# Kernel tuning notes

Measured on AMD Instinct MI355X. Metric: run time of the kernel, lower is better.

Reference implementation:

```python
"""Two layers of a chunk-causal hybrid streaming encoder (Hymba-style parallel head groups),
run for a group of first-chunk requests and a group of later-chunk requests with shared weights.

Layer (pre-RMSNorm, plain residual adds, macaron):
  h = x + 1/2 * SwiGLU_1(RMSNorm(x))
  h = h + W_out [ A(xn) | B(xn) | C(xn) ],  xn = RMSNorm(h), all groups read xn through ONE W_in
  h = h + 1/2 * SwiGLU_2(RMSNorm(h))
final RMSNorm after the last layer.
  A: short gated conv     y = B_g * dwconv3(C_g * h)            (768 ch, 8 groups of 96)
  B: Conformer conv       GLU -> causal dwconv31 (+bias) -> LayerNorm -> swish   (768 ch, 8 groups of 96)
  C: multi-scale pooling  trailing means over 2/4/8/16 frames minus token, per-group linear, per-channel scale
                          (512 ch, 4 groups of 128)
  The final pointwise maps of A and B are the corresponding row blocks of the shared W_out.

Inputs:
  x_prompt      (BATCH, SEQ, D_MODEL)        positions 0..SEQ-1, no history
  x_sample      (DEC_BATCH, DEC_SEQ, D_MODEL) positions PAST_LEN..PAST_LEN+DEC_SEQ-1
  cache_conv_a  (DEPTH, DEC_BATCH, 2, D_A)   last 2 conv inputs (C_g*h) of mixer A
  cache_conv_b  (DEPTH, DEC_BATCH, 30, D_B)  last 30 GLU outputs of mixer B
  cache_pool    (DEPTH, DEC_BATCH, 15, D_C)  last 15 pooling inputs of mixer C
  then the weights.
Outputs (tuple):
  y_prompt (BATCH, SEQ, D_MODEL), y_sample (DEC_BATCH, DEC_SEQ, D_MODEL),
  new_conv_a_prompt (DEPTH, BATCH, 2, D_A), new_conv_b_prompt (DEPTH, BATCH, 30, D_B),
  new_pool_prompt (DEPTH, BATCH, 15, D_C),
  new_conv_a_sample (DEPTH, DEC_BATCH, 2, D_A), new_conv_b_sample (DEPTH, DEC_BATCH, 30, D_B),
  new_pool_sample (DEPTH, DEC_BATCH, 15, D_C)
"""
import jax, jax.numpy as jnp
from jax import lax
import numpy as np

D_MODEL = 2048
BATCH = 2
SEQ = 8192
DEPTH = 2
DEC_BATCH = 8
DEC_SEQ = 64
PAST_LEN = 1024

D_MIX = D_MODEL
D_A = 768
D_B = 768
D_C = 512
K_A = 3
K_B = 31
POOL_WINDOWS = (2, 4, 8, 16)
N_POOL_GROUPS = len(POOL_WINDOWS)
POOL_GROUP = D_C // N_POOL_GROUPS
POOL_PAD = max(POOL_WINDOWS) - 1
D_FF = 5632
D_IN = 3 * D_A + 2 * D_B + D_C
IN_SPLITS = tuple(np.cumsum([D_A, D_A, D_A, D_B, D_B])[:].tolist())
EPS = 1e-6


def _rms(x, g):
    x32 = x.astype(jnp.float32)
    y = x32 * lax.rsqrt(jnp.mean(x32 * x32, axis=-1, keepdims=True) + EPS)
    return (y * g.astype(jnp.float32)).astype(x.dtype)


def _layernorm(x, g, b):
    x32 = x.astype(jnp.float32)
    mu = jnp.mean(x32, axis=-1, keepdims=True)
    xc = x32 - mu
    var = jnp.mean(xc * xc, axis=-1, keepdims=True)
    y = xc * lax.rsqrt(var + EPS) * g.astype(jnp.float32) + b.astype(jnp.float32)
    return y.astype(x.dtype)


def _swiglu(x, wg, wu, wd):
    return (jax.nn.silu(x @ wg) * (x @ wu)) @ wd


def _causal_dwconv(buf, u, w):
    """buf (B, K-1, C) previous inputs, u (B, L, C), w (K, C) -> y (B, L, C), new buf (B, K-1, C)."""
    k, c = w.shape
    full = jnp.concatenate([buf.astype(u.dtype), u], axis=1)
    y = lax.conv_general_dilated(full, w[:, None, :].astype(u.dtype), window_strides=(1,),
                                 padding='VALID', dimension_numbers=('NWC', 'WIO', 'NWC'),
                                 feature_group_count=c)
    return y, full[:, full.shape[1] - (k - 1):]


def _pool_mixer(buf, u, pos0, pool_w, pool_scale):
    """Trailing multi-scale mean (cumulative-sum form) minus token, per-group linear, per-channel scale."""
    bsz, seq_len, _ = u.shape
    full = jnp.concatenate([buf.astype(u.dtype), u], axis=1)
    f32 = full.astype(jnp.float32)
    cs = jnp.concatenate([jnp.zeros((bsz, 1, D_C), jnp.float32), lax.cumsum(f32, axis=1)], axis=1)
    pos = pos0 + jnp.arange(seq_len)
    end = cs[:, POOL_PAD + 1:POOL_PAD + 1 + seq_len]
    means = []
    for g, w in enumerate(POOL_WINDOWS):
        sl = slice(g * POOL_GROUP, (g + 1) * POOL_GROUP)
        s = end[:, :, sl] - cs[:, POOL_PAD + 1 - w:POOL_PAD + 1 - w + seq_len, sl]
        cnt = jnp.minimum(pos + 1, w).astype(jnp.float32)[None, :, None]
        means.append(s / cnt)
    d = (jnp.concatenate(means, axis=-1) - u.astype(jnp.float32)).astype(u.dtype)
    d = d.reshape(bsz, seq_len, N_POOL_GROUPS, POOL_GROUP)
    y = jnp.einsum('blgc,gcd->blgd', d, pool_w).reshape(bsz, seq_len, D_C) * pool_scale
    return y, full[:, full.shape[1] - POOL_PAD:]


def _mixer(xn, buf_a, buf_b, buf_p, pos0, w_in, conv_a_w, conv_b_w, conv_b_bias,
           ln_b_gain, ln_b_bias, pool_w, pool_scale, w_out):
    z = xn @ w_in
    h_a, b_a, c_a, glu_a, glu_g, u_p = jnp.split(z, IN_SPLITS, axis=-1)
    conv_a, nbuf_a = _causal_dwconv(buf_a, c_a * h_a, conv_a_w)
    y_a = b_a * conv_a
    v = glu_a * jax.nn.sigmoid(glu_g)
    conv_b, nbuf_b = _causal_dwconv(buf_b, v, conv_b_w)
    y_b = jax.nn.silu(_layernorm(conv_b + conv_b_bias, ln_b_gain, ln_b_bias))
    y_c, nbuf_p = _pool_mixer(buf_p, u_p, pos0, pool_w, pool_scale)
    out = jnp.concatenate([y_a, y_b, y_c], axis=-1) @ w_out
    return out, nbuf_a, nbuf_b, nbuf_p


def _trunk(x, bufs_a, bufs_b, bufs_p, pos0, ffn1_norm, ffn1_wg, ffn1_wu, ffn1_wd, mix_norm, w_in,
           conv_a_w, conv_b_w, conv_b_bias, ln_b_gain, ln_b_bias, pool_w, pool_scale, w_out,
           ffn2_norm, ffn2_wg, ffn2_wu, ffn2_wd, final_norm):
    h = x
    new_a, new_b, new_p = [], [], []
    for l in range(DEPTH):
        h = h + 0.5 * _swiglu(_rms(h, ffn1_norm[l]), ffn1_wg[l], ffn1_wu[l], ffn1_wd[l])
        m, na, nb, npool = _mixer(_rms(h, mix_norm[l]), bufs_a[l], bufs_b[l], bufs_p[l], pos0,
                                  w_in[l], conv_a_w[l], conv_b_w[l], conv_b_bias[l],
                                  ln_b_gain[l], ln_b_bias[l], pool_w[l], pool_scale[l], w_out[l])
        h = h + m
        h = h + 0.5 * _swiglu(_rms(h, ffn2_norm[l]), ffn2_wg[l], ffn2_wu[l], ffn2_wd[l])
        new_a.append(na)
        new_b.append(nb)
        new_p.append(npool)
    return _rms(h, final_norm), jnp.stack(new_a), jnp.stack(new_b), jnp.stack(new_p)


def setup_inputs(seed: int = 0) -> dict:
    key = jax.random.key(seed)
    ks = jax.random.split(key, 32)
    f = jnp.float32
    nrm = lambda k, shape, s: jax.random.normal(k, shape, f) * s
    return {
        "x_prompt": nrm(ks[0], (BATCH, SEQ, D_MODEL), 1.0),
        "x_sample": nrm(ks[1], (DEC_BATCH, DEC_SEQ, D_MODEL), 1.0),
        "cache_conv_a": nrm(ks[2], (DEPTH, DEC_BATCH, K_A - 1, D_A), 1.0),
        "cache_conv_b": nrm(ks[3], (DEPTH, DEC_BATCH, K_B - 1, D_B), 1.0),
        "cache_pool": nrm(ks[4], (DEPTH, DEC_BATCH, POOL_PAD, D_C), 1.0),
        "ffn1_norm": 1.0 + nrm(ks[5], (DEPTH, D_MODEL), 0.01),
        "ffn1_wg": nrm(ks[6], (DEPTH, D_MODEL, D_FF), D_MODEL ** -0.5),
        "ffn1_wu": nrm(ks[7], (DEPTH, D_MODEL, D_FF), D_MODEL ** -0.5),
        "ffn1_wd": nrm(ks[8], (DEPTH, D_FF, D_MODEL), D_FF ** -0.5),
        "mix_norm": 1.0 + nrm(ks[9], (DEPTH, D_MODEL), 0.01),
        "w_in": nrm(ks[10], (DEPTH, D_MODEL, D_IN), D_MODEL ** -0.5),
        "conv_a_w": nrm(ks[11], (DEPTH, K_A, D_A), K_A ** -0.5),
        "conv_b_w": nrm(ks[12], (DEPTH, K_B, D_B), K_B ** -0.5),
        "conv_b_bias": nrm(ks[13], (DEPTH, D_B), 0.02),
        "ln_b_gain": 1.0 + nrm(ks[14], (DEPTH, D_B), 0.01),
        "ln_b_bias": nrm(ks[15], (DEPTH, D_B), 0.02),
        "pool_w": nrm(ks[16], (DEPTH, N_POOL_GROUPS, POOL_GROUP, POOL_GROUP), POOL_GROUP ** -0.5),
        "pool_scale": 1.0 + nrm(ks[17], (DEPTH, D_C), 0.1),
        "w_out": nrm(ks[18], (DEPTH, D_MIX, D_MODEL), D_MIX ** -0.5),
        "ffn2_norm": 1.0 + nrm(ks[19], (DEPTH, D_MODEL), 0.01),
        "ffn2_wg": nrm(ks[20], (DEPTH, D_MODEL, D_FF), D_MODEL ** -0.5),
        "ffn2_wu": nrm(ks[21], (DEPTH, D_MODEL, D_FF), D_MODEL ** -0.5),
        "ffn2_wd": nrm(ks[22], (DEPTH, D_FF, D_MODEL), D_FF ** -0.5),
        "final_norm": 1.0 + nrm(ks[23], (D_MODEL,), 0.01),
    }


def reference(x_prompt, x_sample, cache_conv_a, cache_conv_b, cache_pool, ffn1_norm, ffn1_wg,
              ffn1_wu, ffn1_wd, mix_norm, w_in, conv_a_w, conv_b_w, conv_b_bias, ln_b_gain,
              ln_b_bias, pool_w, pool_scale, w_out, ffn2_norm, ffn2_wg, ffn2_wu, ffn2_wd, final_norm):
    weights = (ffn1_norm, ffn1_wg, ffn1_wu, ffn1_wd, mix_norm, w_in, conv_a_w, conv_b_w, conv_b_bias,
               ln_b_gain, ln_b_bias, pool_w, pool_scale, w_out, ffn2_norm, ffn2_wg, ffn2_wu, ffn2_wd,
               final_norm)
    bp = x_prompt.shape[0]
    dt = x_prompt.dtype
    zero_a = jnp.zeros((DEPTH, bp, K_A - 1, D_A), dt)
    zero_b = jnp.zeros((DEPTH, bp, K_B - 1, D_B), dt)
    zero_p = jnp.zeros((DEPTH, bp, POOL_PAD, D_C), dt)
    y_prompt, new_a_p, new_b_p, new_pool_p = _trunk(x_prompt, zero_a, zero_b, zero_p, 0, *weights)
    y_sample, new_a_s, new_b_s, new_pool_s = _trunk(x_sample, cache_conv_a, cache_conv_b, cache_pool,
                                                     PAST_LEN, *weights)
    return (y_prompt, y_sample, new_a_p, new_b_p, new_pool_p, new_a_s, new_b_s, new_pool_s)
```

## Files before the change

kernel.hip:

```cpp
#include <hip/hip_runtime.h>
#include <hip/hip_cooperative_groups.h>
#include <cstdio>
#include <cstdint>
namespace cg = cooperative_groups;

#define LAS __attribute__((address_space(3)))
typedef unsigned short bf16_t;
typedef short bf16x8 __attribute__((ext_vector_type(8)));
typedef float f32x4 __attribute__((ext_vector_type(4)));
typedef float f32x2 __attribute__((ext_vector_type(2)));
typedef unsigned u32x4 __attribute__((ext_vector_type(4)));
typedef unsigned u32x2 __attribute__((ext_vector_type(2)));

constexpr int DM = 2048, DFF = 5632, DIN = 4352, DA = 768, DB = 768, DC = 512;
constexpr int MP = 16384, MS = 512, MT = MP + MS;
constexpr float EPS = 1e-6f;
constexpr size_t MiB = 1u << 20;
constexpr size_t WS_SS = 0, WS_W = 1 * MiB, W_LAYER = 157 * MiB;
constexpr size_t W_GU1 = 0, W_D1 = 44 * MiB, W_IN = 66 * MiB, W_OUT = 83 * MiB, W_GU2 = 91 * MiB, W_D2 = 135 * MiB;
constexpr size_t WS_HB = 315 * MiB, WS_ACT = 381 * MiB, WS_CAT = 563 * MiB, WS_SLAB = 629 * MiB, WS_SSP = 645 * MiB, WS_END = 648 * MiB;
constexpr int OFF_A_P = 34603008, OFF_B_P = OFF_A_P + 6144, OFF_P_P = OFF_B_P + 92160, OFF_A_S = OFF_P_P + 30720, OFF_B_S = OFF_A_S + 24576, OFF_P_S = OFF_B_S + 368640;
#ifndef REP_GU
#define REP_GU 1
#endif
// ... 259 lines not shown
        if constexpr (Epi::PREF) {
#pragma unroll
            for (int ai = 0; ai < 2; ++ai)
#pragma unroll
                for (int m = 0; m < 4; ++m) sv[ai * 4 + m] = *(const LAS float*)(lds + STAGE_BYTES + (ui & 1) * 1024 + 4 * (ai * HALF + wr * 64 + m * 16 + fr));
        }
        if constexpr (!Epi::AFTER_DRAIN) { E(acc, cur, wr, wc, fr, fq, sv); S.done(cur); }
        if (!has_next) break;
#pragma unroll
        for (int a = 0; a < 2; ++a)
#pragma unroll
            for (int b = 0; b < 2; ++b)
#pragma unroll
                for (int m = 0; m < 4; ++m)
#pragma unroll
                    for (int n = 0; n < 2; ++n) acc[a][b][m][n] = (f32x4){0.f, 0.f, 0.f, 0.f};
        cur = nxt; cA = nA; cB = nB; ++ui;
        PG8_SS_DMA(cur, ui & 1);
        if constexpr (ALIGN_EPI) { if (wr == 1) PG8_BAR; }
    }
    PG8_WAIT_V(0);
    if constexpr (!ALIGN_EPI) { if (wr == 0) PG8_BAR; }
    PG8_BAR;
#undef PG8_SS_DMA
#undef PG8_SA
#undef PG8_SB
#undef PG8_STAGE
#undef PG8_LDA
#undef PG8_LDB
#undef PG8_MMA
#undef PG8_WAIT_V
#undef PG8_WAIT_L
#undef PG8_BAR
#undef PG8_SCHED
}
}

struct Params { const float* in[24]; float* out; unsigned char* ws; };
enum { I_XP = 0, I_XS, I_CA, I_CB, I_CP, I_N1, I_WG1, I_WU1, I_WD1, I_NM, I_WIN, I_CAW, I_CBW, I_CBB, I_LNG, I_LNB, I_PW, I_PS, I_WOUT, I_N2, I_WG2, I_WU2, I_WD2, I_NF };

__device__ __forceinline__ void tr_item(const float* W, int N, const float* gk, bf16_t* WT, int ldk, int drow0, int k0, int n0, LAS float* scr, int lane) {
    const int l16 = lane & 15, kq = lane >> 4;
    f32x4 v[16];
#pragma unroll
    for (int i = 0; i < 16; ++i) v[i] = *(const f32x4*)(W + (size_t)(k0 + 4 * i + kq) * N + n0 + 4 * l16);
    if (gk) {
#pragma unroll
        for (int i = 0; i < 16; ++i) v[i] = v[i] * gk[k0 + 4 * i + kq]; }
#pragma unroll
    for (int i = 0; i < 16; ++i) { LAS float* d = scr + (4 * i + kq) * 65 + 4 * l16; d[0] = v[i][0]; d[1] = v[i][1]; d[2] = v[i][2]; d[3] = v[i][3]; }
    LDS_WAIT(); asm volatile("" ::: "memory");
    const int c = lane & 7;
#pragma unroll
    for (int j = 0; j < 8; ++j) { const int n = (lane >> 3) + 8 * j; const LAS float* s = scr + (8 * c) * 65 + n;
        u32x4 o; o.x = cvt_pk_bf16(s[0 * 65], s[1 * 65]); o.y = cvt_pk_bf16(s[2 * 65], s[3 * 65]); o.z = cvt_pk_bf16(s[4 * 65], s[5 * 65]); o.w = cvt_pk_bf16(s[6 * 65], s[7 * 65]);
        *(u32x4*)(WT + (size_t)(drow0 + n) * ldk + k0 + 8 * c) = o; }
    LDS_WAIT(); asm volatile("" ::: "memory");
}

__device__ __forceinline__ void prologue(const Params& p, LAS unsigned char* lds, int G) {
    const int tid = threadIdx.x, lane = tid & 63, wave = __builtin_amdgcn_readfirstlane(tid >> 6);
    const int gw = blockIdx.x * 8 + wave, NGW = G * 8;
    float* ss = (float*)(p.ws + WS_SS);
    for (int b = blockIdx.x; b < 256; b += G) {
        const int layer = b >> 7, g = (b >> 5) & 3, n0 = (b & 31) * 64;
        LAS float* Bs = (LAS float*)lds;
        LAS float* As = (LAS float*)(lds + 32768);
        const float* wo = p.in[I_WOUT] + (size_t)layer * DM * DM + (size_t)(1536 + g * 128) * DM + n0;
        const float* ps = p.in[I_PS] + layer * DC + g * 128;
        const float* pw = p.in[I_PW] + (size_t)(layer * 4 + g) * 128 * 128;
#pragma unroll
        for (int i = 0; i < 4; ++i) { const int e = (i * 512 + tid) * 4, d = e >> 6, n = e & 63; const f32x4 v = *(const f32x4*)(wo + (size_t)d * DM + n) * ps[d]; *(LAS f32x4*)(Bs + d * 64 + n) = v; }
#pragma unroll
        for (int i = 0; i < 8; ++i) { const int e = (i * 512 + tid) * 4, c = e >> 7, d = e & 127; const f32x4 v = *(const f32x4*)(pw + e); LAS float* dp = As + c * 129 + d; dp[0] = v[0]; dp[1] = v[1]; dp[2] = v[2]; dp[3] = v[3]; }
        __syncthreads();
        float a[16];
#pragma unroll
        for (int i = 0; i < 16; ++i) a[i] = 0.f;
        for (int d = 0; d < 128; ++d) { const float bv = Bs[d * 64 + lane];
#pragma unroll
            for (int i = 0; i < 16; ++i) a[i] += As[(wave * 16 + i) * 129 + d] * bv; }
        bf16_t* dst = (bf16_t*)(p.ws + WS_W + (size_t)layer * W_LAYER + W_OUT) + (size_t)(n0 + lane) * DM + 1536 + g * 128 + wave * 16;
        u32x4 o0, o1;
        o0.x = cvt_pk_bf16(a[0], a[1]); o0.y = cvt_pk_bf16(a[2], a[3]); o0.z = cvt_pk_bf16(a[4], a[5]); o0.w = cvt_pk_bf16(a[6], a[7]);
        o1.x = cvt_pk_bf16(a[8], a[9]); o1.y = cvt_pk_bf16(a[10], a[11]); o1.z = cvt_pk_bf16(a[12], a[13]); o1.w = cvt_pk_bf16(a[14], a[15]);
        *(u32x4*)dst = o0; *(u32x4*)(dst + 8) = o1;
        __syncthreads();
    }
    LAS float* scr = (LAS float*)(lds + wave * 16640);
    constexpr int PER_LAYER = 2816 * 6 + 2176 + 768;
#pragma unroll 1
    for (int it = gw; it < 2 * PER_LAYER; it += NGW) {
        const int layer = it >= PER_LAYER ? 1 : 0; int r = it - layer * PER_LAYER;
        unsigned char* wl = p.ws + WS_W + (size_t)layer * W_LAYER;
        const float* W; const float* gk = nullptr; bf16_t* WT; int N, ldk, nnb, kind = 0;
        if (r < 2816) { W = p.in[I_WG1] + (size_t)layer * DM * DFF; gk = p.in[I_N1] + layer * DM; WT = (bf16_t*)(wl + W_GU1); N = DFF; ldk = DM; nnb = 88; kind = 1; }
        else if ((r -= 2816) < 2816) { W = p.in[I_WU1] + (size_t)layer * DM * DFF; gk = p.in[I_N1] + layer * DM; WT = (bf16_t*)(wl + W_GU1); N = DFF; ldk = DM; nnb = 88; kind = 2; }
        else if ((r -= 2816) < 2816) { W = p.in[I_WD1] + (size_t)layer * DFF * DM; WT = (bf16_t*)(wl + W_D1); N = DM; ldk = DFF; nnb = 32; }
        else if ((r -= 2816) < 2176) { W = p.in[I_WIN] + (size_t)layer * DM * DIN; gk = p.in[I_NM] + layer * DM; WT = (bf16_t*)(wl + W_IN); N = DIN; ldk = DM; nnb = 68; }
        else if ((r -= 2176) < 768) { W = p.in[I_WOUT] + (size_t)layer * DM * DM; WT = (bf16_t*)(wl + W_OUT); N = DM; ldk = DM; nnb = 32; }
        else if ((r -= 768) < 2816) { W = p.in[I_WG2] + (size_t)layer * DM * DFF; gk = p.in[I_N2] + layer * DM; WT = (bf16_t*)(wl + W_GU2); N = DFF; ldk = DM; nnb = 88; kind = 1; }
        else if ((r -= 2816) < 2816) { W = p.in[I_WU2] + (size_t)layer * DM * DFF; gk = p.in[I_N2] + layer * DM; WT = (bf16_t*)(wl + W_GU2); N = DFF; ldk = DM; nnb = 88; kind = 2; }
        else { r -= 2816; W = p.in[I_WD2] + (size_t)layer * DFF * DM; WT = (bf16_t*)(wl + W_D2); N = DM; ldk = DFF; nnb = 32; }
        const int kb = r / nnb, nb = r - kb * nnb, k0 = kb * 64, n0 = nb * 64;
        const int drow0 = kind ? ((n0 >> 7) * 256 + (kind - 1) * 128 + (n0 & 127)) : n0;
        tr_item(W, N, gk, WT, ldk, drow0, k0, n0, scr, lane);
    }
    bf16_t* hb = (bf16_t*)(p.ws + WS_HB);
    for (int m = gw; m < MT; m += NGW) {
        const float* xr = (m < MP) ? p.in[I_XP] + (size_t)m * DM : p.in[I_XS] + (size_t)(m - MP) * DM;
        float s = 0.f;
#pragma unroll
        for (int j = 0; j < 4; ++j) { const f32x4 v0 = *(const f32x4*)(xr + j * 512 + lane * 8), v1 = *(const f32x4*)(xr + j * 512 + lane * 8 + 4);
            s += (v0[0] * v0[0] + v0[1] * v0[1]) + (v0[2] * v0[2] + v0[3] * v0[3]) + (v1[0] * v1[0] + v1[1] * v1[1]) + (v1[2] * v1[2] + v1[3] * v1[3]);
            u32x4 w; w.x = cvt_pk_bf16(v0[0], v0[1]); w.y = cvt_pk_bf16(v0[2], v0[3]); w.z = cvt_pk_bf16(v1[0], v1[1]); w.w = cvt_pk_bf16(v1[2], v1[3]);
            *(u32x4*)(hb + (size_t)m * DM + j * 512 + lane * 8) = w; }
        s = wave_sum(s);
        if (lane == 0) ss[m] = s;
    }
}

__device__ __forceinline__ void ld8_bf16(const bf16_t* p, float (&v)[8]) {
    const u32x4 w = *(const u32x4*)p;
    v[0] = bf_lo(w.x); v[1] = bf_hi(w.x); v[2] = bf_lo(w.y); v[3] = bf_hi(w.y); v[4] = bf_lo(w.z); v[5] = bf_hi(w.z); v[6] = bf_lo(w.w); v[7] = bf_hi(w.w);
}
__device__ __forceinline__ void ld8_f32(const float* p, float (&v)[8]) {
    const f32x4 a = *(const f32x4*)p, b = *(const f32x4*)(p + 4);
    v[0] = a[0]; v[1] = a[1]; v[2] = a[2]; v[3] = a[3]; v[4] = b[0]; v[5] = b[1]; v[6] = b[2]; v[7] = b[3];
}
__device__ __forceinline__ void st8_f32(float* p, const float (&v)[8]) {
    *(f32x4*)p = (f32x4){v[0], v[1], v[2], v[3]}; *(f32x4*)(p + 4) = (f32x4){v[4], v[5], v[6], v[7]};
}
__device__ __forceinline__ void st8_bf16(bf16_t* p, const float (&v)[8]) {
    u32x4 w; w.x = cvt_pk_bf16(v[0], v[1]); w.y = cvt_pk_bf16(v[2], v[3]); w.z = cvt_pk_bf16(v[4], v[5]); w.w = cvt_pk_bf16(v[6], v[7]);
    *(u32x4*)p = w;
}

constexpr int TOK = 16, HALO = 30, VROWS = TOK + HALO, CH = 384;
__device__ __forceinline__ void mixer_mid(const Params& p, LAS unsigned char* lds, int G, int layer) {
    int tid = threadIdx.x; asm volatile("" : "+v"(tid));
    const int lane = tid & 63, wave = __builtin_amdgcn_readfirstlane(tid >> 6);
    LAS float* vt = (LAS float*)lds;
    LAS float* cb = (LAS float*)(lds + VROWS * CH * 4);
    const bf16_t* z = (const bf16_t*)(p.ws + WS_ACT);
    bf16_t* cat = (bf16_t*)(p.ws + WS_CAT);
    const float* caw = p.in[I_CAW] + layer * 3 * DA;
    const float* cbw = p.in[I_CBW] + layer * 31 * DB;
    const float* cbb = p.in[I_CBB] + layer * DB;
    const float* lng = p.in[I_LNG] + layer * DB;
    const float* lnb = p.in[I_LNB] + layer * DB;
    constexpr int NCH = MT / TOK, NCH_X = NCH / 8;
    static_assert(NCH % 8 == 0, "chunks divide over the XCDs");
    const int mx_x = (G % 8 == 0) ? (int)(blockIdx.x & 7) : 0, mx_r = (G % 8 == 0) ? (int)(blockIdx.x >> 3) : (int)blockIdx.x, mx_n = (G % 8 == 0) ? G / 8 : G, mx_tot = (G % 8 == 0) ? NCH_X : NCH;
    for (int ci = mx_r; ci < mx_tot; ci += mx_n) {
        const int ch = mx_x * NCH_X + ci;
        const bool samp = ch >= MP / TOK;
        int seq, l0, L;
        if (!samp) { seq = ch >> 9; l0 = (ch & 511) * TOK; L = 8192; } else { const int cs = ch - MP / TOK; seq = cs >> 2; l0 = (cs & 3) * TOK; L = 64; }
        const int row0 = ch * TOK;
        const bool lastc = (l0 + TOK == L), fast = (l0 >= 32);
        const float* hist_a = p.in[I_CA] + (size_t)(layer * 8 + seq) * 2 * DA;
        const float* hist_b = p.in[I_CB] + (size_t)(layer * 8 + seq) * 30 * DB;
        const float* hist_p = p.in[I_CP] + (size_t)(layer * 8 + seq) * 15 * DC;
        float* out_a = p.out + (samp ? OFF_A_S + (layer * 8 + seq) * 2 * DA : OFF_A_P + (layer * 2 + seq) * 2 * DA);
        float* out_b = p.out + (samp ? OFF_B_S + (layer * 8 + seq) * 30 * DB : OFF_B_P + (layer * 2 + seq) * 30 * DB);
        float* out_p = p.out + (samp ? OFF_P_S + (layer * 8 + seq) * 15 * DC : OFF_P_P + (layer * 2 + seq) * 15 * DC);
        u32x4 ra[5], rg[5];
#define MIX_VLOAD(hc_) do { _Pragma("unroll") for (int i = 0; i < 5; ++i) { const int it = tid + 512 * i; if (it < VROWS * (CH / 8)) { const int j = it / (CH / 8), cl = (it - j * (CH / 8)) * 8; \
            const bf16_t* zr = z + (size_t)(row0 - HALO + j) * DIN + (hc_) * CH + cl; ra[i] = *(const u32x4*)(zr + 2304); rg[i] = *(const u32x4*)(zr + 3072); } } } while (0)
        if (fast) MIX_VLOAD(0);
#pragma unroll 1
        for (int hc = 0; hc < 2; ++hc) {
            if (fast) {
#pragma unroll
                for (int i = 0; i < 5; ++i) { const int it = tid + 512 * i; if (it < VROWS * (CH / 8)) { const int j = it / (CH / 8), cl = (it - j * (CH / 8)) * 8, c8 = hc * CH + cl;
                    float v[8];
                    v[0] = bf_lo(ra[i].x) * sigmoidf_(bf_lo(rg[i].x)); v[1] = bf_hi(ra[i].x) * sigmoidf_(bf_hi(rg[i].x));
                    v[2] = bf_lo(ra[i].y) * sigmoidf_(bf_lo(rg[i].y)); v[3] = bf_hi(ra[i].y) * sigmoidf_(bf_hi(rg[i].y));
                    v[4] = bf_lo(ra[i].z) * sigmoidf_(bf_lo(rg[i].z)); v[5] = bf_hi(ra[i].z) * sigmoidf_(bf_hi(rg[i].z));
                    v[6] = bf_lo(ra[i].w) * sigmoidf_(bf_lo(rg[i].w)); v[7] = bf_hi(ra[i].w) * sigmoidf_(bf_hi(rg[i].w));
                    *(LAS f32x4*)(vt + j * CH + cl) = (f32x4){v[0], v[1], v[2], v[3]}; *(LAS f32x4*)(vt + j * CH + cl + 4) = (f32x4){v[4], v[5], v[6], v[7]};
                    if (lastc && j >= TOK) st8_f32(out_b + (size_t)(j - TOK) * DB + c8, v); } }
                if (hc == 0) MIX_VLOAD(1);
            } else
#pragma unroll 1
            for (int it = tid; it < VROWS * (CH / 8); it += 512) {
                const int j = it / (CH / 8), cl = (it - j * (CH / 8)) * 8, c8 = hc * CH + cl, l = l0 - HALO + j;
                float v[8];
                if (l >= 0) { const bf16_t* zr = z + (size_t)(row0 - HALO + j) * DIN; float a[8], g[8]; ld8_bf16(zr + 2304 + c8, a); ld8_bf16(zr + 3072 + c8, g);
#pragma unroll
                    for (int i = 0; i < 8; ++i) v[i] = a[i] * sigmoidf_(g[i]); }
                else if (samp) ld8_f32(hist_b + (size_t)(30 + l) * DB + c8, v);
                else {
#pragma unroll
                    for (int i = 0; i < 8; ++i) v[i] = 0.f; }
                *(LAS f32x4*)(vt + j * CH + cl) = (f32x4){v[0], v[1], v[2], v[3]}; *(LAS f32x4*)(vt + j * CH + cl + 4) = (f32x4){v[4], v[5], v[6], v[7]};
                if (lastc && j >= TOK) st8_f32(out_b + (size_t)(j - TOK) * DB + c8, v);
            }
            __syncthreads();
            if (tid < CH) {
                const int c = hc * CH + tid;
                float wv[31];
#pragma unroll
                for (int k = 0; k < 31; ++k) wv[k] = cbw[k * DB + c];
                const float bias = cbb[c];
                float o[TOK];
#pragma unroll
                for (int i = 0; i < TOK; ++i) o[i] = bias;
                const LAS float* vp = vt + tid;
#pragma unroll
                for (int jj = 0; jj < VROWS; ++jj) { const float x = vp[jj * CH];
#pragma unroll
                    for (int i = 0; i < TOK; ++i) { if (jj - i >= 0 && jj - i <= 30) o[i] += wv[(jj - i >= 0 && jj - i <= 30) ? jj - i : 0] * x; } }
#pragma unroll
                for (int i = 0; i < TOK; ++i) cb[i * DB + c] = o[i];
            }
            __syncthreads();
        }
#pragma unroll 1
        for (int tt = 0; tt < 2; ++tt) { const int tk = wave * 2 + tt; f32x2 x[6]; float s = 0.f;
#pragma unroll
            for (int i = 0; i < 6; ++i) { x[i] = *(const LAS f32x2*)(cb + tk * DB + 128 * i + 2 * lane); s += x[i].x + x[i].y; }
            const float mean = wave_sum(s) * (1.f / DB); float q2 = 0.f;
#pragma unroll
            for (int i = 0; i < 6; ++i) { x[i].x -= mean; x[i].y -= mean; q2 += x[i].x * x[i].x + x[i].y * x[i].y; }
            const float rstd = __builtin_amdgcn_rsqf(wave_sum(q2) * (1.f / DB) + EPS);
#pragma unroll
            for (int i = 0; i < 6; ++i) { const int c = 128 * i + 2 * lane; const f32x2 gg = *(const f32x2*)(lng + c), bb = *(const f32x2*)(lnb + c);
                const float y0 = siluf_(x[i].x * rstd * gg.x + bb.x), y1 = siluf_(x[i].y * rstd * gg.y + bb.y);
                *(unsigned*)(cat + (size_t)(row0 + tk) * DM + DA + c) = cvt_pk_bf16(y0, y1); } }
        if (fast) {
#pragma unroll 1
            for (int i = 0; i < 3; ++i) { const int it = tid + 512 * i, tk = it / 96, c8 = (it - tk * 96) * 8; const size_t row = row0 + tk; const bf16_t* zr = z + row * DIN + c8;
                u32x4 qa[3], qc[3], qb;
#pragma unroll
                for (int q = 0; q < 3; ++q) { qa[q] = *(const u32x4*)(zr - (2 - q) * DIN); qc[q] = *(const u32x4*)(zr - (2 - q) * DIN + 1536); }
                qb = *(const u32x4*)(zr + 768);
                float y[8], t[8], w[8];
#pragma unroll
                for (int e = 0; e < 8; ++e) y[e] = 0.f;
#pragma unroll
                for (int q = 0; q < 3; ++q) { ld8_f32(caw + q * DA + c8, w);
                    t[0] = bf_lo(qa[q].x) * bf_lo(qc[q].x); t[1] = bf_hi(qa[q].x) * bf_hi(qc[q].x); t[2] = bf_lo(qa[q].y) * bf_lo(qc[q].y); t[3] = bf_hi(qa[q].y) * bf_hi(qc[q].y);
                    t[4] = bf_lo(qa[q].z) * bf_lo(qc[q].z); t[5] = bf_hi(qa[q].z) * bf_hi(qc[q].z); t[6] = bf_lo(qa[q].w) * bf_lo(qc[q].w); t[7] = bf_hi(qa[q].w) * bf_hi(qc[q].w);
#pragma unroll
                    for (int e = 0; e < 8; ++e) y[e] += w[e] * t[e]; }
                y[0] *= bf_lo(qb.x); y[1] *= bf_hi(qb.x); y[2] *= bf_lo(qb.y); y[3] *= bf_hi(qb.y); y[4] *= bf_lo(qb.z); y[5] *= bf_hi(qb.z); y[6] *= bf_lo(qb.w); y[7] *= bf_hi(qb.w);
                st8_bf16(cat + row * DM + c8, y);
                if (lastc && tk >= TOK - 2) st8_f32(out_a + (size_t)(tk - (TOK - 2)) * DA + c8, t); }
#pragma unroll 1
            for (int i = 0; i < 2; ++i) { const int it = tid + 512 * i, tk = it >> 6, c8 = (it & 63) * 8; const size_t row = row0 + tk; const int w = 2 << (c8 >> 7);
                const bf16_t* zr = z + row * DIN + 3840 + c8;
                u32x4 r[16];
#pragma unroll
                for (int q = 0; q < 16; ++q) { r[q] = (u32x4){0u, 0u, 0u, 0u}; if (q < w) r[q] = *(const u32x4*)(zr - (size_t)q * DIN); }
                float sm[8], u0[8];
                u0[0] = bf_lo(r[0].x); u0[1] = bf_hi(r[0].x); u0[2] = bf_lo(r[0].y); u0[3] = bf_hi(r[0].y); u0[4] = bf_lo(r[0].z); u0[5] = bf_hi(r[0].z); u0[6] = bf_lo(r[0].w); u0[7] = bf_hi(r[0].w);
#pragma unroll
                for (int e = 0; e < 8; ++e) sm[e] = u0[e];
#pragma unroll
                for (int q = 1; q < 16; ++q) { sm[0] += bf_lo(r[q].x); sm[1] += bf_hi(r[q].x); sm[2] += bf_lo(r[q].y); sm[3] += bf_hi(r[q].y); sm[4] += bf_lo(r[q].z); sm[5] += bf_hi(r[q].z); sm[6] += bf_lo(r[q].w); sm[7] += bf_hi(r[q].w); }
                const float rc = 1.f / (float)w; float d[8];
#pragma unroll
                for (int e = 0; e < 8; ++e) d[e] = sm[e] * rc - u0[e];
                st8_bf16(cat + row * DM + 1536 + c8, d);
                if (lastc && tk >= 1) st8_f32(out_p + (size_t)(tk - 1) * DC + c8, u0); }
        } else {
#pragma unroll 1
        for (int it = tid; it < TOK * 96; it += 512) {
            const int tk = it / 96, c8 = (it - tk * 96) * 8, l = l0 + tk; const size_t row = row0 + tk;
            float t[8], y[8], b[8];
#pragma unroll
            for (int i = 0; i < 8; ++i) y[i] = 0.f;
#pragma unroll
            for (int q = 0; q < 3; ++q) { const int lq = l - 2 + q;
                if (lq >= 0) { const bf16_t* zr = z + (row - 2 + q) * DIN; float a[8], c[8]; ld8_bf16(zr + c8, a); ld8_bf16(zr + 1536 + c8, c);
#pragma unroll
                    for (int i = 0; i < 8; ++i) t[i] = a[i] * c[i]; }
                else if (samp) ld8_f32(hist_a + (size_t)(2 + lq) * DA + c8, t);
                else {
#pragma unroll
                    for (int i = 0; i < 8; ++i) t[i] = 0.f; }
                float w[8]; ld8_f32(caw + q * DA + c8, w);
#pragma unroll
                for (int i = 0; i < 8; ++i) y[i] += w[i] * t[i]; }
            ld8_bf16(z + row * DIN + 768 + c8, b);
#pragma unroll
            for (int i = 0; i < 8; ++i) y[i] *= b[i];
            st8_bf16(cat + row * DM + c8, y);
            if (lastc && tk >= TOK - 2) st8_f32(out_a + (size_t)(tk - (TOK - 2)) * DA + c8, t);
        }
#pragma unroll 1
        for (int it = tid; it < TOK * 64; it += 512) {
            const int tk = it >> 6, c8 = (it & 63) * 8, l = l0 + tk; const size_t row = row0 + tk;
            const int w = 2 << (c8 >> 7);
            float u0[8], s[8];
            ld8_bf16(z + row * DIN + 3840 + c8, u0);
#pragma unroll
            for (int i = 0; i < 8; ++i) s[i] = u0[i];
#pragma unroll 1
            for (int q = 1; q < w; ++q) { const int lq = l - q; float uq[8];
                if (lq >= 0) ld8_bf16(z + (row - q) * DIN + 3840 + c8, uq);
                else if (samp) ld8_f32(hist_p + (size_t)(15 + lq) * DC + c8, uq);
                else break;
#pragma unroll
                for (int i = 0; i < 8; ++i) s[i] += uq[i]; }
            const int cnt = samp ? w : (l + 1 < w ? l + 1 : w);
            const float rc = 1.f / (float)cnt; float d[8];
#pragma unroll
            for (int i = 0; i < 8; ++i) d[i] = s[i] * rc - u0[i];
            st8_bf16(cat + row * DM + 1536 + c8, d);
            if (lastc && tk >= 1) st8_f32(out_p + (size_t)(tk - 1) * DC + c8, u0);
        }
        }
        __syncthreads();
    }
}

__device__ __forceinline__ void sample_fixup(const Params& p, int G, float* ss_out) {
    int tid = threadIdx.x; asm volatile("" : "+v"(tid));
    const int lane = tid & 63, wave = __builtin_amdgcn_readfirstlane(tid >> 6);
    bf16_t* hb = (bf16_t*)(p.ws + WS_HB);
    const float* slab = (const float*)(p.ws + WS_SLAB);
    for (int m = blockIdx.x * 8 + wave; m < MS; m += G * 8) {
        bf16_t* hr = hb + (size_t)(MP + m) * DM; float s = 0.f;
#pragma unroll
        for (int j = 0; j < 4; ++j) { const int c = j * 512 + lane * 8; float b[8]; ld8_bf16(hr + c, b);
            f32x4 v0 = (f32x4){b[0], b[1], b[2], b[3]}, v1 = (f32x4){b[4], b[5], b[6], b[7]};
#pragma unroll
            for (int q = 0; q < 4; ++q) { const float* sr = slab + (size_t)q * (MS * DM) + (size_t)m * DM + c; v0 += *(const f32x4*)sr; v1 += *(const f32x4*)(sr + 4); }
            u32x4 w; w.x = cvt_pk_bf16(v0[0], v0[1]); w.y = cvt_pk_bf16(v0[2], v0[3]); w.z = cvt_pk_bf16(v1[0], v1[1]); w.w = cvt_pk_bf16(v1[2], v1[3]);
            *(u32x4*)(hr + c) = w;
            const float r[8] = {bf_lo(w.x), bf_hi(w.x), bf_lo(w.y), bf_hi(w.y), bf_lo(w.z), bf_hi(w.z), bf_lo(w.w), bf_hi(w.w)};
#pragma unroll
            for (int e = 0; e < 8; ++e) s += r[e] * r[e]; }
        s = wave_sum(s);
        if (lane == 0) ss_out[MP + m] = s;
    }
    const float* ssp = (const float*)(p.ws + WS_SSP);
    for (int r2 = blockIdx.x * 8 + wave; r2 < MP / 2; r2 += G * 8) {
        const int row = r2 * 2 + (lane >> 5);
        float v = ssp[(size_t)row * 32 + (lane & 31)];
#pragma unroll
        for (int o = 1; o < 32; o <<= 1) v += __shfl_xor(v, o);
        if ((lane & 31) == 0) ss_out[row] = v;
    }
}

__device__ __forceinline__ void final_norm(const Params& p, int G) {
    int tid = threadIdx.x; asm volatile("" : "+v"(tid));
    const int lane = tid & 63, wave = __builtin_amdgcn_readfirstlane(tid >> 6);
    const int gw = blockIdx.x * 8 + wave, NGW = G * 8;
    const float* ss = (const float*)(p.ws + WS_SS) + 6 * MT;
    const float* gn = p.in[I_NF];
    const bf16_t* hb = (const bf16_t*)(p.ws + WS_HB);
    for (int m = gw; m < MT; m += NGW) {
        const float rinv = __builtin_amdgcn_rsqf(ss[m] * (1.f / DM) + EPS);
        float* orow = p.out + (size_t)m * DM;
#pragma unroll
        for (int j = 0; j < 4; ++j) { const int c = j * 512 + lane * 8; float b[8], g[8]; ld8_bf16(hb + (size_t)m * DM + c, b); ld8_f32(gn + c, g);
#pragma unroll
            for (int e = 0; e < 8; ++e) b[e] = b[e] * rinv * g[e];
            st8_f32(orow + c, b); }
    }
}

__device__ __forceinline__ void final_fused(const Params& p, int G) {
    int tid = threadIdx.x; asm volatile("" : "+v"(tid));
    const int lane = tid & 63, wave = __builtin_amdgcn_readfirstlane(tid >> 6);
    const int gw = blockIdx.x * 8 + wave, NGW = G * 8;
    const float* gn = p.in[I_NF];
    const bf16_t* hb = (const bf16_t*)(p.ws + WS_HB);
    const float* ssp = (const float*)(p.ws + WS_SSP);
    const float* slab = (const float*)(p.ws + WS_SLAB);
    for (int m = gw; m < MT; m += NGW) {
        float b[4][8]; float s;
#pragma unroll
        for (int j = 0; j < 4; ++j) ld8_bf16(hb + (size_t)m * DM + j * 512 + lane * 8, b[j]);
        if (m < MP) {
            float v = ssp[(size_t)m * 32 + (lane & 31)];
#pragma unroll
            for (int o = 1; o < 32; o <<= 1) v += __shfl_xor(v, o);
            s = v;
        } else {
            s = 0.f;
#pragma unroll
            for (int j = 0; j < 4; ++j) {
#pragma unroll
                for (int q = 0; q < 4; ++q) { float t[8]; ld8_f32(slab + (size_t)q * (MS * DM) + (size_t)(m - MP) * DM + j * 512 + lane * 8, t);
#pragma unroll
                    for (int e = 0; e < 8; ++e) b[j][e] += t[e]; }
#pragma unroll
                for (int e = 0; e < 8; ++e) s += b[j][e] * b[j][e]; }
            s = wave_sum(s);
        }
        const float rinv = __builtin_amdgcn_rsqf(s * (1.f / DM) + EPS);
        float* orow = p.out + (size_t)m * DM;
#pragma unroll
        for (int j = 0; j < 4; ++j) { const int c = j * 512 + lane * 8; float g[8]; ld8_f32(gn + c, g);
#pragma unroll
            for (int e = 0; e < 8; ++e) b[j][e] = b[j][e] * rinv * g[e];
            st8_f32(orow + c, b[j]); }
    }
}

#define XB_TMO      128
#define XB_XCNT(j)  (256  + 64 * (j))
#define XB_XSUB(j)  (1280 + 64 * (j))
#define XB_XGEN(j)  (2304 + 64 * (j))
#define XB_TOP      3328
#define XB_TOPGEN   3392
#define XCD_BAR_WORDS 3456
#define XB_SPIN_CAP (1u << 22)
__device__ __forceinline__ unsigned xb_ld(unsigned* p)              { return __hip_atomic_load(p, __ATOMIC_RELAXED, __HIP_MEMORY_SCOPE_AGENT); }
__device__ __forceinline__ unsigned xb_add(unsigned* p, unsigned v) { return __hip_atomic_fetch_add(p, v, __ATOMIC_RELAXED, __HIP_MEMORY_SCOPE_AGENT); }
__device__ __forceinline__ unsigned xb_xcc_id() { return (unsigned)__builtin_amdgcn_s_getreg((3 << 11) | 20) & 0xFu; }
#define XB_SPIN(cond, bar) do { unsigned _sp = 0; while (cond) { __builtin_amdgcn_s_sleep(1); \
    if ((++_sp & 255u) == 0u) { if (xb_ld(&(bar)[XB_TMO])) break; if (_sp > XB_SPIN_CAP) { atomicAdd(&(bar)[XB_TMO], 1u); break; } } } } while (0)
struct XcdBarrier { unsigned* bar; unsigned x; volatile LAS unsigned* st; };
__device__ __forceinline__ XcdBarrier xcd_barrier_post(unsigned* bar, volatile LAS unsigned* st) {
    XcdBarrier b; b.bar = bar; b.x = xb_xcc_id(); b.st = st;
    if (threadIdx.x == 0) (void)xb_add(&bar[XB_XCNT(b.x)], 1u);
    return b;
}
__device__ __forceinline__ void xcd_barrier_complete(unsigned* bar, unsigned x, unsigned& nloc, unsigned& nx) {
    const unsigned G = gridDim.x * gridDim.y * gridDim.z;
    unsigned sum, cnt, mine, sp = 0u;
    for (;;) {
        sum = 0u; cnt = 0u; mine = 0u;
#pragma unroll
        for (unsigned j = 0; j < 16; ++j) { const unsigned c = xb_ld(&bar[XB_XCNT(j)]); sum += c; cnt += (c > 0u) ? 1u : 0u; mine = (j == x) ? c : mine; }
        if (sum == G) break;
        __builtin_amdgcn_s_sleep(1);
        if ((++sp & 255u) == 0u) { if (xb_ld(&bar[XB_TMO])) break; if (sp > XB_SPIN_CAP) { atomicAdd(&bar[XB_TMO], 1u); break; } }
    }
    nloc = mine > 0u ? mine : 1u; nx = cnt > 0u ? cnt : 1u;
}
__device__ __forceinline__ void xcd_barrier(const XcdBarrier& b) {
    asm volatile("s_waitcnt vmcnt(0)" ::: "memory");
    __syncthreads();
    if (threadIdx.x == 0) {
        unsigned* bar = b.bar;
        __builtin_amdgcn_s_waitcnt(0);
        unsigned nloc = b.st[0], nx = b.st[1];
        if (nloc == 0u) { xcd_barrier_complete(bar, b.x, nloc, nx); b.st[0] = nloc; b.st[1] = nx; }
        const unsigned old = xb_add(&bar[XB_XSUB(b.x)], 1u);
        const unsigned gen = old / nloc;
        if (old + 1u == (gen + 1u) * nloc) {
            __builtin_amdgcn_fence(__ATOMIC_RELEASE, "agent");
            asm volatile("s_waitcnt vmcnt(0)" ::: "memory");
            const unsigned og = xb_add(&bar[XB_TOP], 1u);
            const unsigned tg = og / nx;
            if (og + 1u == (tg + 1u) * nx) xb_add(&bar[XB_TOPGEN], 1u);
            else XB_SPIN(xb_ld(&bar[XB_TOPGEN]) == tg, bar);
            __builtin_amdgcn_fence(__ATOMIC_ACQUIRE, "agent");
            xb_add(&bar[XB_XGEN(b.x)], 1u);
            asm volatile("s_waitcnt vmcnt(0)" ::: "memory");
        } else {
            XB_SPIN(xb_ld(&bar[XB_XGEN(b.x)]) == gen, bar);
            __builtin_amdgcn_fence(__ATOMIC_ACQUIRE, "agent");
            asm volatile("s_waitcnt vmcnt(0)" ::: "memory");
        }
    }
    __syncthreads();
}

__global__ void __launch_bounds__(512, 2) fwd_megakernel(Params p) {
    extern __shared__ __attribute__((aligned(16))) unsigned char lds_raw[];
    LAS unsigned char* lds = (LAS unsigned char*)lds_raw;
// ... 90 lines not shown
```

Before: 5.349 ms.

## Unify mixer edge paths, prefetch next chunk, stage pooling inputs in LDS

Merges the fast and edge code paths of the mixer so edge chunks use the vectorized loads, then patch out-of-range rows from history or zeros. The first conv-B tile of the next chunk is prefetched into registers while the current chunk's LayerNorm and mixer A/C work run. Pooling inputs (31 rows) are staged once in LDS instead of being re-read from global memory per window. This costs extra register pressure and an added barrier. Edge chunks may now issue unconditional loads at negative row offsets before overwriting them, which can read outside the buffer.

```diff
diff --git a/kernel.hip b/kernel.hip
--- a/kernel.hip
+++ b/kernel.hip
@@ -435,51 +435,43 @@
     constexpr int NCH = MT / TOK, NCH_X = NCH / 8;
     static_assert(NCH % 8 == 0, "chunks divide over the XCDs");
     const int mx_x = (G % 8 == 0) ? (int)(blockIdx.x & 7) : 0, mx_r = (G % 8 == 0) ? (int)(blockIdx.x >> 3) : (int)blockIdx.x, mx_n = (G % 8 == 0) ? G / 8 : G, mx_tot = (G % 8 == 0) ? NCH_X : NCH;
+    u32x4 ra[5], rg[5]; bool preloaded = false;
+#define MIX_VLOAD(hc_, row0_) do { _Pragma("unroll") for (int i = 0; i < 5; ++i) { const int it = tid + 512 * i; if (it < VROWS * (CH / 8)) { const int j = it / (CH / 8), cl = (it - j * (CH / 8)) * 8; \
+            const bf16_t* zr = z + ((ptrdiff_t)(row0_) - HALO + j) * DIN + (hc_) * CH + cl; ra[i] = *(const u32x4*)(zr + 2304); rg[i] = *(const u32x4*)(zr + 3072); } } } while (0)
     for (int ci = mx_r; ci < mx_tot; ci += mx_n) {
         const int ch = mx_x * NCH_X + ci;
         const bool samp = ch >= MP / TOK;
         int seq, l0, L;
         if (!samp) { seq = ch >> 9; l0 = (ch & 511) * TOK; L = 8192; } else { const int cs = ch - MP / TOK; seq = cs >> 2; l0 = (cs & 3) * TOK; L = 64; }
         const int row0 = ch * TOK;
-        const bool lastc = (l0 + TOK == L), fast = (l0 >= 32);
+        const bool lastc = (l0 + TOK == L), edge = (l0 < 32);
         const float* hist_a = p.in[I_CA] + (size_t)(layer * 8 + seq) * 2 * DA;
         const float* hist_b = p.in[I_CB] + (size_t)(layer * 8 + seq) * 30 * DB;
         const float* hist_p = p.in[I_CP] + (size_t)(layer * 8 + seq) * 15 * DC;
         float* out_a = p.out + (samp ? OFF_A_S + (layer * 8 + seq) * 2 * DA : OFF_A_P + (layer * 2 + seq) * 2 * DA);
         float* out_b = p.out + (samp ? OFF_B_S + (layer * 8 + seq) * 30 * DB : OFF_B_P + (layer * 2 + seq) * 30 * DB);
         float* out_p = p.out + (samp ? OFF_P_S + (layer * 8 + seq) * 15 * DC : OFF_P_P + (layer * 2 + seq) * 15 * DC);
-        u32x4 ra[5], rg[5];
-#define MIX_VLOAD(hc_) do { _Pragma("unroll") for (int i = 0; i < 5; ++i) { const int it = tid + 512 * i; if (it < VROWS * (CH / 8)) { const int j = it / (CH / 8), cl = (it - j * (CH / 8)) * 8; \
-            const bf16_t* zr = z + (size_t)(row0 - HALO + j) * DIN + (hc_) * CH + cl; ra[i] = *(const u32x4*)(zr + 2304); rg[i] = *(const u32x4*)(zr + 3072); } } } while (0)
-        if (fast) MIX_VLOAD(0);
+        if (!preloaded) MIX_VLOAD(0, row0);
+        preloaded = false;
 #pragma unroll 1
         for (int hc = 0; hc < 2; ++hc) {
-            if (fast) {
-#pragma unroll
-                for (int i = 0; i < 5; ++i) { const int it = tid + 512 * i; if (it < VROWS * (CH / 8)) { const int j = it / (CH / 8), cl = (it - j * (CH / 8)) * 8, c8 = hc * CH + cl;
-                    float v[8];
-                    v[0] = bf_lo(ra[i].x) * sigmoidf_(bf_lo(rg[i].x)); v[1] = bf_hi(ra[i].x) * sigmoidf_(bf_hi(rg[i].x));
-                    v[2] = bf_lo(ra[i].y) * sigmoidf_(bf_lo(rg[i].y)); v[3] = bf_hi(ra[i].y) * sigmoidf_(bf_hi(rg[i].y));
-                    v[4] = bf_lo(ra[i].z) * sigmoidf_(bf_lo(rg[i].z)); v[5] = bf_hi(ra[i].z) * sigmoidf_(bf_hi(rg[i].z));
-                    v[6] = bf_lo(ra[i].w) * sigmoidf_(bf_lo(rg[i].w)); v[7] = bf_hi(ra[i].w) * sigmoidf_(bf_hi(rg[i].w));
-                    *(LAS f32x4*)(vt + j * CH + cl) = (f32x4){v[0], v[1], v[2], v[3]}; *(LAS f32x4*)(vt + j * CH + cl + 4) = (f32x4){v[4], v[5], v[6], v[7]};
-                    if (lastc && j >= TOK) st8_f32(out_b + (size_t)(j - TOK) * DB + c8, v); } }
-                if (hc == 0) MIX_VLOAD(1);
-            } else
-#pragma unroll 1
-            for (int it = tid; it < VROWS * (CH / 8); it += 512) {
-                const int j = it / (CH / 8), cl = (it - j * (CH / 8)) * 8, c8 = hc * CH + cl, l = l0 - HALO + j;
+#pragma unroll
+            for (int i = 0; i < 5; ++i) { const int it = tid + 512 * i; if (it < VROWS * (CH / 8)) { const int j = it / (CH / 8), cl = (it - j * (CH / 8)) * 8, c8 = hc * CH + cl;
                 float v[8];
-                if (l >= 0) { const bf16_t* zr = z + (size_t)(row0 - HALO + j) * DIN; float a[8], g[8]; ld8_bf16(zr + 2304 + c8, a); ld8_bf16(zr + 3072 + c8, g);
-#pragma unroll
-                    for (int i = 0; i < 8; ++i) v[i] = a[i] * sigmoidf_(g[i]); }
-                else if (samp) ld8_f32(hist_b + (size_t)(30 + l) * DB + c8, v);
-                else {
-#pragma unroll
-                    for (int i = 0; i < 8; ++i) v[i] = 0.f; }
+                v[0] = bf_lo(ra[i].x) * sigmoidf_(bf_lo(rg[i].x)); v[1] = bf_hi(ra[i].x) * sigmoidf_(bf_hi(rg[i].x));
+                v[2] = bf_lo(ra[i].y) * sigmoidf_(bf_lo(rg[i].y)); v[3] = bf_hi(ra[i].y) * sigmoidf_(bf_hi(rg[i].y));
+                v[4] = bf_lo(ra[i].z) * sigmoidf_(bf_lo(rg[i].z)); v[5] = bf_hi(ra[i].z) * sigmoidf_(bf_hi(rg[i].z));
+                v[6] = bf_lo(ra[i].w) * sigmoidf_(bf_lo(rg[i].w)); v[7] = bf_hi(ra[i].w) * sigmoidf_(bf_hi(rg[i].w));
+                if (edge) { const int l = l0 - HALO + j;
+                    if (l < 0) { if (samp) ld8_f32(hist_b + (size_t)(30 + l) * DB + c8, v); else {
+#pragma unroll
+                        for (int e = 0; e < 8; ++e) v[e] = 0.f; } } }
                 *(LAS f32x4*)(vt + j * CH + cl) = (f32x4){v[0], v[1], v[2], v[3]}; *(LAS f32x4*)(vt + j * CH + cl + 4) = (f32x4){v[4], v[5], v[6], v[7]};
-                if (lastc && j >= TOK) st8_f32(out_b + (size_t)(j - TOK) * DB + c8, v);
-            }
+                if (lastc && j >= TOK) st8_f32(out_b + (size_t)(j - TOK) * DB + c8, v); } }
+            if (hc == 0) MIX_VLOAD(1, row0);
+            else {
+#pragma unroll
+                for (int i = 0; i < 4; ++i) { const int it = tid + 512 * i; if (it < 31 * 64) { const int j = it >> 6, c8 = (it & 63) * 8; ra[i] = *(const u32x4*)(z + ((ptrdiff_t)row0 - 15 + j) * DIN + 3840 + c8); } } }
             __syncthreads();
             if (tid < CH) {
                 const int c = hc * CH + tid;
@@ -500,6 +492,16 @@
             }
             __syncthreads();
         }
+#pragma unroll
+        for (int i = 0; i < 4; ++i) { const int it = tid + 512 * i; if (it < 31 * 64) { const int j = it >> 6, c8 = (it & 63) * 8; const u32x4 r = ra[i];
+            float u[8] = {bf_lo(r.x), bf_hi(r.x), bf_lo(r.y), bf_hi(r.y), bf_lo(r.z), bf_hi(r.z), bf_lo(r.w), bf_hi(r.w)};
+            if (edge) { const int l = l0 - 15 + j;
+                if (l < 0) { if (samp) ld8_f32(hist_p + (size_t)(15 + l) * DC + c8, u); else {
+#pragma unroll
+                    for (int e = 0; e < 8; ++e) u[e] = 0.f; } } }
+            *(LAS f32x4*)(vt + j * DC + c8) = (f32x4){u[0], u[1], u[2], u[3]}; *(LAS f32x4*)(vt + j * DC + c8 + 4) = (f32x4){u[4], u[5], u[6], u[7]}; } }
+        { const int cin = ci + mx_n;
+          if (cin < mx_tot) { MIX_VLOAD(0, (mx_x * NCH_X + cin) * TOK); preloaded = true; } }
 #pragma unroll 1
         for (int tt = 0; tt < 2; ++tt) { const int tk = wave * 2 + tt; f32x2 x[6]; float s = 0.f;
 #pragma unroll
@@ -512,92 +514,44 @@
             for (int i = 0; i < 6; ++i) { const int c = 128 * i + 2 * lane; const f32x2 gg = *(const f32x2*)(lng + c), bb = *(const f32x2*)(lnb + c);
                 const float y0 = siluf_(x[i].x * rstd * gg.x + bb.x), y1 = siluf_(x[i].y * rstd * gg.y + bb.y);
                 *(unsigned*)(cat + (size_t)(row0 + tk) * DM + DA + c) = cvt_pk_bf16(y0, y1); } }
-        if (fast) {
-#pragma unroll 1
-            for (int i = 0; i < 3; ++i) { const int it = tid + 512 * i, tk = it / 96, c8 = (it - tk * 96) * 8; const size_t row = row0 + tk; const bf16_t* zr = z + row * DIN + c8;
-                u32x4 qa[3], qc[3], qb;
-#pragma unroll
-                for (int q = 0; q < 3; ++q) { qa[q] = *(const u32x4*)(zr - (2 - q) * DIN); qc[q] = *(const u32x4*)(zr - (2 - q) * DIN + 1536); }
-                qb = *(const u32x4*)(zr + 768);
-                float y[8], t[8], w[8];
-#pragma unroll
-                for (int e = 0; e < 8; ++e) y[e] = 0.f;
-#pragma unroll
-                for (int q = 0; q < 3; ++q) { ld8_f32(caw + q * DA + c8, w);
-                    t[0] = bf_lo(qa[q].x) * bf_lo(qc[q].x); t[1] = bf_hi(qa[q].x) * bf_hi(qc[q].x); t[2] = bf_lo(qa[q].y) * bf_lo(qc[q].y); t[3] = bf_hi(qa[q].y) * bf_hi(qc[q].y);
-                    t[4] = bf_lo(qa[q].z) * bf_lo(qc[q].z); t[5] = bf_hi(qa[q].z) * bf_hi(qc[q].z); t[6] = bf_lo(qa[q].w) * bf_lo(qc[q].w); t[7] = bf_hi(qa[q].w) * bf_hi(qc[q].w);
-#pragma unroll
-                    for (int e = 0; e < 8; ++e) y[e] += w[e] * t[e]; }
-                y[0] *= bf_lo(qb.x); y[1] *= bf_hi(qb.x); y[2] *= bf_lo(qb.y); y[3] *= bf_hi(qb.y); y[4] *= bf_lo(qb.z); y[5] *= bf_hi(qb.z); y[6] *= bf_lo(qb.w); y[7] *= bf_hi(qb.w);
-                st8_bf16(cat + row * DM + c8, y);
-                if (lastc && tk >= TOK - 2) st8_f32(out_a + (size_t)(tk - (TOK - 2)) * DA + c8, t); }
-#pragma unroll 1
-            for (int i = 0; i < 2; ++i) { const int it = tid + 512 * i, tk = it >> 6, c8 = (it & 63) * 8; const size_t row = row0 + tk; const int w = 2 << (c8 >> 7);
-                const bf16_t* zr = z + row * DIN + 3840 + c8;
-                u32x4 r[16];
-#pragma unroll
-                for (int q = 0; q < 16; ++q) { r[q] = (u32x4){0u, 0u, 0u, 0u}; if (q < w) r[q] = *(const u32x4*)(zr - (size_t)q * DIN); }
-                float sm[8], u0[8];
-                u0[0] = bf_lo(r[0].x); u0[1] = bf_hi(r[0].x); u0[2] = bf_lo(r[0].y); u0[3] = bf_hi(r[0].y); u0[4] = bf_lo(r[0].z); u0[5] = bf_hi(r[0].z); u0[6] = bf_lo(r[0].w); u0[7] = bf_hi(r[0].w);
-#pragma unroll
-                for (int e = 0; e < 8; ++e) sm[e] = u0[e];
-#pragma unroll
-                for (int q = 1; q < 16; ++q) { sm[0] += bf_lo(r[q].x); sm[1] += bf_hi(r[q].x); sm[2] += bf_lo(r[q].y); sm[3] += bf_hi(r[q].y); sm[4] += bf_lo(r[q].z); sm[5] += bf_hi(r[q].z); sm[6] += bf_lo(r[q].w); sm[7] += bf_hi(r[q].w); }
-                const float rc = 1.f / (float)w; float d[8];
-#pragma unroll
-                for (int e = 0; e < 8; ++e) d[e] = sm[e] * rc - u0[e];
-                st8_bf16(cat + row * DM + 1536 + c8, d);
-                if (lastc && tk >= 1) st8_f32(out_p + (size_t)(tk - 1) * DC + c8, u0); }
-        } else {
-#pragma unroll 1
-        for (int it = tid; it < TOK * 96; it += 512) {
-            const int tk = it / 96, c8 = (it - tk * 96) * 8, l = l0 + tk; const size_t row = row0 + tk;
-            float t[8], y[8], b[8];
-#pragma unroll
-            for (int i = 0; i < 8; ++i) y[i] = 0.f;
-#pragma unroll
-            for (int q = 0; q < 3; ++q) { const int lq = l - 2 + q;
-                if (lq >= 0) { const bf16_t* zr = z + (row - 2 + q) * DIN; float a[8], c[8]; ld8_bf16(zr + c8, a); ld8_bf16(zr + 1536 + c8, c);
-#pragma unroll
-                    for (int i = 0; i < 8; ++i) t[i] = a[i] * c[i]; }
-                else if (samp) ld8_f32(hist_a + (size_t)(2 + lq) * DA + c8, t);
-                else {
-#pragma unroll
-                    for (int i = 0; i < 8; ++i) t[i] = 0.f; }
-                float w[8]; ld8_f32(caw + q * DA + c8, w);
-#pragma unroll
-                for (int i = 0; i < 8; ++i) y[i] += w[i] * t[i]; }
-            ld8_bf16(z + row * DIN + 768 + c8, b);
-#pragma unroll
-            for (int i = 0; i < 8; ++i) y[i] *= b[i];
+#pragma unroll 1
+        for (int i = 0; i < 3; ++i) { const int it = tid + 512 * i, tk = it / 96, c8 = (it - tk * 96) * 8, l = l0 + tk; const size_t row = row0 + tk; const bf16_t* zr = z + row * DIN + c8;
+            u32x4 qa[3], qc[3], qb;
+#pragma unroll
+            for (int q = 0; q < 3; ++q) { qa[q] = *(const u32x4*)(zr - (ptrdiff_t)(2 - q) * DIN); qc[q] = *(const u32x4*)(zr - (ptrdiff_t)(2 - q) * DIN + 1536); }
+            qb = *(const u32x4*)(zr + 768);
+            float y[8], t[8], w[8];
+#pragma unroll
+            for (int e = 0; e < 8; ++e) y[e] = 0.f;
+#pragma unroll
+            for (int q = 0; q < 3; ++q) { ld8_f32(caw + q * DA + c8, w);
+                t[0] = bf_lo(qa[q].x) * bf_lo(qc[q].x); t[1] = bf_hi(qa[q].x) * bf_hi(qc[q].x); t[2] = bf_lo(qa[q].y) * bf_lo(qc[q].y); t[3] = bf_hi(qa[q].y) * bf_hi(qc[q].y);
+                t[4] = bf_lo(qa[q].z) * bf_lo(qc[q].z); t[5] = bf_hi(qa[q].z) * bf_hi(qc[q].z); t[6] = bf_lo(qa[q].w) * bf_lo(qc[q].w); t[7] = bf_hi(qa[q].w) * bf_hi(qc[q].w);
+                if (edge) { const int lq = l - 2 + q;
+                    if (lq < 0) { if (samp) ld8_f32(hist_a + (size_t)(2 + lq) * DA + c8, t); else {
+#pragma unroll
+                        for (int e = 0; e < 8; ++e) t[e] = 0.f; } } }
+#pragma unroll
+                for (int e = 0; e < 8; ++e) y[e] += w[e] * t[e]; }
+            y[0] *= bf_lo(qb.x); y[1] *= bf_hi(qb.x); y[2] *= bf_lo(qb.y); y[3] *= bf_hi(qb.y); y[4] *= bf_lo(qb.z); y[5] *= bf_hi(qb.z); y[6] *= bf_lo(qb.w); y[7] *= bf_hi(qb.w);
             st8_bf16(cat + row * DM + c8, y);
-            if (lastc && tk >= TOK - 2) st8_f32(out_a + (size_t)(tk - (TOK - 2)) * DA + c8, t);
-        }
-#pragma unroll 1
-        for (int it = tid; it < TOK * 64; it += 512) {
-            const int tk = it >> 6, c8 = (it & 63) * 8, l = l0 + tk; const size_t row = row0 + tk;
-            const int w = 2 << (c8 >> 7);
-            float u0[8], s[8];
-            ld8_bf16(z + row * DIN + 3840 + c8, u0);
-#pragma unroll
-            for (int i = 0; i < 8; ++i) s[i] = u0[i];
-#pragma unroll 1
-            for (int q = 1; q < w; ++q) { const int lq = l - q; float uq[8];
-                if (lq >= 0) ld8_bf16(z + (row - q) * DIN + 3840 + c8, uq);
-                else if (samp) ld8_f32(hist_p + (size_t)(15 + lq) * DC + c8, uq);
-                else break;
-#pragma unroll
-                for (int i = 0; i < 8; ++i) s[i] += uq[i]; }
-            const int cnt = samp ? w : (l + 1 < w ? l + 1 : w);
-            const float rc = 1.f / (float)cnt; float d[8];
-#pragma unroll
-            for (int i = 0; i < 8; ++i) d[i] = s[i] * rc - u0[i];
+            if (lastc && tk >= TOK - 2) st8_f32(out_a + (size_t)(tk - (TOK - 2)) * DA + c8, t); }
+        __syncthreads();
+#pragma unroll 1
+        for (int i = 0; i < 2; ++i) { const int it = tid + 512 * i, tk = it >> 6, c8 = (it & 63) * 8, l = l0 + tk; const size_t row = row0 + tk; const int w = 2 << (c8 >> 7);
+            const LAS float* up = vt + (15 + tk) * DC + c8;
+            const f32x4 u0a = *(const LAS f32x4*)up, u0b = *(const LAS f32x4*)(up + 4);
+            f32x4 sa = u0a, sb = u0b;
+            for (int q = 1; q < w; ++q) { sa += *(const LAS f32x4*)(up - q * DC); sb += *(const LAS f32x4*)(up - q * DC + 4); }
+            const int cnt = (samp || l + 1 >= w) ? w : l + 1;
+            const float rc = 1.f / (float)cnt; float d[8], u0[8];
+#pragma unroll
+            for (int e = 0; e < 4; ++e) { u0[e] = u0a[e]; u0[4 + e] = u0b[e]; d[e] = sa[e] * rc - u0a[e]; d[4 + e] = sb[e] * rc - u0b[e]; }
             st8_bf16(cat + row * DM + 1536 + c8, d);
-            if (lastc && tk >= 1) st8_f32(out_p + (size_t)(tk - 1) * DC + c8, u0);
-        }
-        }
+            if (lastc && tk >= 1) st8_f32(out_p + (size_t)(tk - 1) * DC + c8, u0); }
         __syncthreads();
     }
+#undef MIX_VLOAD
 }
 
 __device__ __forceinline__ void sample_fixup(const Params& p, int G, float* ss_out) {
```

Result: no change. 5.361 ms, median of 2 (+0.2%).
